# Kernel tuning notes

Measured on AMD Instinct MI355X. Metric: run time of the kernel, lower is better.

## Reference

```python
"""Hybrid post-norm decoder layer stack (DeepNorm residual scaling).

Each layer is ONE mixer sub-layer with three parallel branches fed by the same
residual-stream input x (already LayerNorm-ed by the previous layer's post-norm):
  A) mLSTM matrix memory (xLSTM), chunkwise-parallel with running-max stabiliser
  B) short gated depthwise width-3 causal convolution (LFM2 / Hymba style)
  C) 4-head cross-attention into 256 fixed memory tokens
One combined input projection supplies every branch's q/k/v/gates, a SiLU gate
path per branch and three per-channel sigmoid merge gates. Each branch is
projected to D_MODEL, the branches are merged by their sigmoid gates and summed,
then one output projection; x <- LayerNorm(alpha * x + sublayer(x)).

Inputs:  x (BATCH, SEQ, D_MODEL), mem (BATCH, MEM_LEN, D_MODEL), per-layer params
         stacked on a leading DEPTH axis.
Output:  (BATCH, SEQ, D_MODEL)
"""
import jax, jax.numpy as jnp
from jax import lax
import numpy as np

D_MODEL = 4096
BATCH = 4
SEQ = 2048
DEPTH = 1

MEM_LEN = 256
M_HEADS = 8
M_QK_DIM = 256
M_V_DIM = 512
M_QK = M_HEADS * M_QK_DIM
M_V = M_HEADS * M_V_DIM
CHUNK = 64
F_BIAS_LO = 3.0
F_BIAS_HI = 6.0
CONV_WIDTH = 2048
CONV_K = 3
X_HEADS = 4
X_HEAD_DIM = 512
X_W = X_HEADS * X_HEAD_DIM
N_BRANCH = 3
SPLIT_SIZES = (M_QK, M_QK, M_V, M_V, M_V, M_HEADS, M_HEADS,
               CONV_WIDTH, CONV_WIDTH, CONV_WIDTH, CONV_WIDTH,
               X_W, X_W, N_BRANCH * D_MODEL)
VALUE_SLOTS = (2, 9)
F_SLOT = 6
D_IN = sum(SPLIT_SIZES)
DEEPNORM_ALPHA = (2 * DEPTH) ** 0.25
DEEPNORM_BETA = (8 * DEPTH) ** -0.25
LN_EPS = 1e-5


def _layernorm(x, w, b):
    xf = x.astype(jnp.float32)
    mu = xf.mean(-1, keepdims=True)
    var = jnp.mean(jnp.square(xf - mu), -1, keepdims=True)
    return ((xf - mu) * lax.rsqrt(var + LN_EPS)).astype(x.dtype) * w + b


def _mlstm_chunk(carry, inp):
    c_st, n_st, m_st = carry
    q, k, v, ig, lf = inp
    L = q.shape[2]
    b = jnp.cumsum(lf, axis=-1)
    g = b[..., -1]
    causal = jnp.tril(jnp.ones((L, L), dtype=bool))
    log_d = jnp.where(causal, b[..., :, None] - b[..., None, :] + ig[..., None, :], -jnp.inf)
    m_inter = b + m_st[..., None]
    m_t = jnp.maximum(log_d.max(-1), m_inter)
    s = jnp.einsum('bhtk,bhjk->bhtj', q, k) * jnp.exp(log_d - m_t[..., None])
    inter = jnp.exp(m_inter - m_t)
    num = jnp.einsum('bhtj,bhjv->bhtv', s, v) + inter[..., None] * jnp.einsum('bhtk,bhkv->bhtv', q, c_st)
    den = s.sum(-1) + inter * jnp.einsum('bhtk,bhk->bht', q, n_st)
    h = num / jnp.maximum(jnp.abs(den), jnp.exp(-m_t))[..., None]
    w = g[..., None] - b + ig
    m_new = jnp.maximum(g + m_st, w.max(-1))
    decay = jnp.exp(g + m_st - m_new)
    wk = jnp.exp(w - m_new[..., None])[..., None] * k
    c_new = decay[..., None, None] * c_st + jnp.einsum('bhjk,bhjv->bhkv', wk, v)
    n_new = decay[..., None] * n_st + wk.sum(2)
    return (c_new, n_new, m_new), h


def _mlstm(q, k, v, i_pre, f_pre):
    Bsz, S, H, dk = q.shape
    dv = v.shape[-1]
    nc = S // CHUNK
    f32 = jnp.float32

    def to_chunks(t):
        t = t.astype(f32).reshape((Bsz, nc, CHUNK, H) + t.shape[3:])
        return jnp.moveaxis(jnp.moveaxis(t, 1, 0), 3, 2)

    qc = to_chunks(q) * (dk ** -0.5)
    kc, vc = to_chunks(k), to_chunks(v)
    ic = to_chunks(i_pre)
    fc = jax.nn.log_sigmoid(to_chunks(f_pre))
    init = (jnp.zeros((Bsz, H, dk, dv), f32), jnp.zeros((Bsz, H, dk), f32), jnp.zeros((Bsz, H), f32))
    _, hs = lax.scan(_mlstm_chunk, init, (qc, kc, vc, ic, fc))
    hs = jnp.moveaxis(jnp.moveaxis(hs, 0, 1), 3, 2)
    return hs.reshape(Bsz, S, H, dv)


def _layer(x, mem, w_in, b_in, conv_w, mh_norm_w, w_mem_kv, w_proj_m, w_proj_c, w_proj_x, w_out, ln_w, ln_b):
    Bsz, S, _ = x.shape
    u = x @ w_in + b_in
    idx = [int(t) for t in np.cumsum(SPLIT_SIZES)[:-1]]
    mq, mk, mv, mo, mz, mi, mf, cb, cc, cx, cz, xq, xz, gates = jnp.split(u, idx, axis=-1)

    hm = _mlstm(mq.reshape(Bsz, S, M_HEADS, M_QK_DIM), mk.reshape(Bsz, S, M_HEADS, M_QK_DIM),
                mv.reshape(Bsz, S, M_HEADS, M_V_DIM), mi, mf)
    mu = hm.mean(-1, keepdims=True)
    var = jnp.mean(jnp.square(hm - mu), -1, keepdims=True)
    hm = (hm - mu) * lax.rsqrt(var + LN_EPS)
    hm = hm.reshape(Bsz, S, M_V).astype(x.dtype) * mh_norm_w
    y_m = hm * jax.nn.sigmoid(mo) * jax.nn.silu(mz)

    conv_out = lax.conv_general_dilated(cc * cx, conv_w[:, None, :], window_strides=(1,),
                                        padding=[(CONV_K - 1, 0)],
                                        dimension_numbers=('NWC', 'WIO', 'NWC'),
                                        feature_group_count=CONV_WIDTH)
    y_c = cb * conv_out * jax.nn.silu(cz)

    kv = mem @ w_mem_kv
    k_mem, v_mem = jnp.split(kv, 2, axis=-1)
    q = xq.reshape(Bsz, S, X_HEADS, X_HEAD_DIM)
    k_mem = k_mem.reshape(Bsz, -1, X_HEADS, X_HEAD_DIM)
    v_mem = v_mem.reshape(Bsz, -1, X_HEADS, X_HEAD_DIM)
    scores = jnp.einsum('bshd,bmhd->bhsm', q, k_mem).astype(jnp.float32) * (X_HEAD_DIM ** -0.5)
    p = jax.nn.softmax(scores, axis=-1).astype(x.dtype)
    attn = jnp.einsum('bhsm,bmhd->bshd', p, v_mem).reshape(Bsz, S, X_W)
    y_x = attn * jax.nn.silu(xz)

    g_m, g_c, g_x = jnp.split(jax.nn.sigmoid(gates), N_BRANCH, axis=-1)
    merged = g_m * (y_m @ w_proj_m) + g_c * (y_c @ w_proj_c) + g_x * (y_x @ w_proj_x)
    out = merged @ w_out
    return _layernorm(DEEPNORM_ALPHA * x + out, ln_w, ln_b)


def setup_inputs(seed: int = 0) -> dict:
    key = jax.random.key(seed)
    ks = jax.random.split(key, 14)
    nrm = jax.random.normal
    beta = DEEPNORM_BETA
    col_scale = jnp.concatenate([jnp.full((s,), beta if i in VALUE_SLOTS else 1.0, jnp.float32)
                                 for i, s in enumerate(SPLIT_SIZES)])
    w_in = nrm(ks[0], (DEPTH, D_MODEL, D_IN), jnp.float32) * (D_MODEL ** -0.5) * col_scale
    f_off = sum(SPLIT_SIZES[:F_SLOT])
    b_in = 0.01 * nrm(ks[1], (DEPTH, D_IN), jnp.float32)
    b_in = b_in.at[:, f_off:f_off + M_HEADS].add(jnp.linspace(F_BIAS_LO, F_BIAS_HI, M_HEADS))
    conv_w = nrm(ks[2], (DEPTH, CONV_K, CONV_WIDTH), jnp.float32) * (CONV_K ** -0.5)
    mh_norm_w = 1.0 + 0.02 * nrm(ks[3], (DEPTH, M_V), jnp.float32)
    kv_scale = jnp.concatenate([jnp.ones((X_W,), jnp.float32), jnp.full((X_W,), beta, jnp.float32)])
    w_mem_kv = nrm(ks[4], (DEPTH, D_MODEL, 2 * X_W), jnp.float32) * (D_MODEL ** -0.5) * kv_scale
    w_proj_m = nrm(ks[5], (DEPTH, M_V, D_MODEL), jnp.float32) * (M_V ** -0.5) * beta
    w_proj_c = nrm(ks[6], (DEPTH, CONV_WIDTH, D_MODEL), jnp.float32) * (CONV_WIDTH ** -0.5) * beta
    w_proj_x = nrm(ks[7], (DEPTH, X_W, D_MODEL), jnp.float32) * (X_W ** -0.5) * beta
    w_out = nrm(ks[8], (DEPTH, D_MODEL, D_MODEL), jnp.float32) * (D_MODEL ** -0.5) * beta
    ln_w = 1.0 + 0.02 * nrm(ks[9], (DEPTH, D_MODEL), jnp.float32)
    ln_b = 0.02 * nrm(ks[10], (DEPTH, D_MODEL), jnp.float32)
    x = nrm(ks[11], (BATCH, SEQ, D_MODEL), jnp.float32)
    mem = nrm(ks[12], (BATCH, MEM_LEN, D_MODEL), jnp.float32)
    return {"x": x, "mem": mem, "w_in": w_in, "b_in": b_in, "conv_w": conv_w,
            "mh_norm_w": mh_norm_w, "w_mem_kv": w_mem_kv, "w_proj_m": w_proj_m,
            "w_proj_c": w_proj_c, "w_proj_x": w_proj_x, "w_out": w_out,
            "ln_w": ln_w, "ln_b": ln_b}


def reference(x, mem, w_in, b_in, conv_w, mh_norm_w, w_mem_kv, w_proj_m, w_proj_c, w_proj_x, w_out, ln_w, ln_b):
    for l in range(DEPTH):
        x = _layer(x, mem, w_in[l], b_in[l], conv_w[l], mh_norm_w[l], w_mem_kv[l],
                   w_proj_m[l], w_proj_c[l], w_proj_x[l], w_out[l], ln_w[l], ln_b[l])
    return x
```

## Files before the change

kernel.hip:

```cpp
#include <hip/hip_runtime.h>
#include <cstdio>
#include <cstdint>

#define LAS __attribute__((address_space(3)))
#define GAS __attribute__((address_space(1)))
typedef unsigned short bf16_t;
typedef short bf16x8 __attribute__((ext_vector_type(8)));
typedef float f32x4 __attribute__((ext_vector_type(4)));
typedef float f32x2 __attribute__((ext_vector_type(2)));
typedef unsigned u32x4 __attribute__((ext_vector_type(4)));
typedef unsigned u32x2 __attribute__((ext_vector_type(2)));

constexpr int NB = 4, SEQ = 2048, T = NB * SEQ, D = 4096;
constexpr int DIN = 40976, NU = 41216;
constexpr int MEMLEN = 256, TM = NB * MEMLEN;
constexpr int UQ = 0, UK = 2048, UV = 4096, UO = 8192, UZ = 12288, UCB = 16384, UCC = 18432, UCX = 20480, UCZ = 22528,
              UXQ = 24576, UXZ = 26624, UG = 28672, UI = 40960, UF = 40968;
constexpr float LN_EPS = 1e-5f;
constexpr float DN_ALPHA = 1.189207115002721f;

constexpr size_t MiB = 1u << 20;
constexpr size_t WS_CTL = 0, CTL_ZERO_BYTES = 1 * MiB;
constexpr size_t WS_BU = 1 * MiB;
constexpr size_t WS_XB = 2 * MiB;
constexpr size_t WS_MEMB = 66 * MiB;
constexpr size_t WS_WINT = 74 * MiB;
constexpr size_t WS_WKVT = 396 * MiB;
constexpr size_t WS_WPMT = 428 * MiB;
constexpr size_t WS_WPCXT = 460 * MiB;
constexpr size_t WS_WOT = 492 * MiB;
constexpr size_t WS_U = 524 * MiB;
constexpr size_t WS_KMEM = 1168 * MiB;
constexpr size_t WS_VT = 1172 * MiB;
constexpr size_t WS_SC = 1176 * MiB;
constexpr size_t WS_PB = 1208 * MiB;
constexpr size_t WS_HRAW = 1224 * MiB;
constexpr size_t WS_YM = 1288 * MiB;
constexpr size_t WS_YCX = 1352 * MiB;
constexpr size_t WS_MERGED = 1416 * MiB;
constexpr size_t WS_GB = 1480 * MiB;
constexpr size_t WS_END = 1672 * MiB;
constexpr int CW_BAR = 4096;

constexpr int RING_BYTES = 131072;
constexpr int LDSCTL_OFF = RING_BYTES, MISC_OFF = LDSCTL_OFF + 320;
constexpr int EPI_OFF = RING_BYTES + 1024, EPI_WAVE_BYTES = 16 * 144;
constexpr int LDS_BYTES = 163840;
static_assert(EPI_OFF + 8 * EPI_WAVE_BYTES <= LDS_BYTES, "LDS map");
constexpr int NWAVES = 8;

typedef __bf16 bf16x2_t __attribute__((ext_vector_type(2)));
__device__ __forceinline__ unsigned cvt_pk_bf16_asm(float lo, float hi) { unsigned r; asm("v_cvt_pk_bf16_f32 %0, %1, %2" : "=v"(r) : "v"(lo), "v"(hi)); return r; }
__device__ __forceinline__ unsigned cvt_pk_bf16(float lo, float hi) { const bf16x2_t v = __builtin_convertvector((f32x2){lo, hi}, bf16x2_t); return __builtin_bit_cast(unsigned, v); }
__device__ __forceinline__ float bf_lo(unsigned w) { return __uint_as_float(w << 16); }
__device__ __forceinline__ float bf_hi(unsigned w) { return __uint_as_float(w & 0xffff0000u); }
__device__ __forceinline__ float bf2f(bf16_t h) { return __uint_as_float(((unsigned)h) << 16); }
__device__ __forceinline__ float sigmoidf_(float x) { return __builtin_amdgcn_rcpf(1.0f + __expf(-x)); }
__device__ __forceinline__ float wave_sum(float v) {
#pragma unroll
    for (int o = 1; o < 64; o <<= 1) v += __shfl_xor(v, o);
    return v;
}
__device__ __forceinline__ float wave_max(float v) {
#pragma unroll
    for (int o = 1; o < 64; o <<= 1) v = fmaxf(v, __shfl_xor(v, o));
    return v;
}
#define LDS_WAIT() asm volatile("s_waitcnt lgkmcnt(0)" ::: "memory")
#define VM_WAIT() asm volatile("s_waitcnt vmcnt(0)" ::: "memory")

namespace pg8 {
constexpr int BM = 256, BK = 64, HALF = 128, HTB = HALF * BK * 2, STAGE_BYTES = 8 * HTB;
__host__ __device__ __forceinline__ int lds_byte(int r, int c) { const int st = (r >> 4) * 2 + (c >> 5), rr = r & 15, cc = c & 31, ob = rr * 64 + cc * 2; return st * 1024 + (ob ^ (((ob >> 9) & 1) << 5)); }
__host__ __device__ __forceinline__ void stage_rc(int b, int& R, int& C) { const int st = b / 1024, sb = b % 1024, swz = sb ^ (((sb >> 9) & 1) << 5); R = (st >> 1) * 16 + swz / 64; C = (st & 1) * 32 + (swz % 64) / 2; }
__host__ __device__ __forceinline__ int perm32(int rho) { const int n = rho >> 4, i = rho & 15; return 8 * (i >> 2) + 4 * n + (i & 3); }

struct Unit { unsigned A; unsigned B; int nt, pm, pn, kind; };

__device__ __forceinline__ bool tile_map(long L, int nM, int nN, int& pm, int& pn) {
    const int nwg = nM * nN; if (L >= nwg) return false;
    int wgid = (int)L; { const int q = nwg / 8, r = nwg % 8, xcd = wgid % 8, off = wgid / 8; wgid = (xcd < r ? xcd * (q + 1) : r * (q + 1) + (xcd - r) * q) + off; }
    const int nig = 8 * nN, gid = wgid / nig, fm = gid * 8, gsz = (nM - fm) < 8 ? (nM - fm) : 8;
    pm = fm + ((wgid % nig) % gsz); pn = (wgid % nig) / gsz; return true;
}

template <class Epi, class Sched, bool ALIGN_EPI, bool SP2, bool APACK, bool BPACK>
__device__ __forceinline__ void gemm_phase(LAS unsigned char* lds, const unsigned char* wsbase, const int lda, const int ldb, const Sched& S, const Epi& E) {
    const int tid = threadIdx.x, wid = __builtin_amdgcn_readfirstlane(tid >> 6), lane = tid & 63, wr = wid >> 2, wc = wid & 3, fr = lane & 15, fq = lane >> 4;
    unsigned voffA[2], voffB[2];
#pragma unroll
    for (int i = 0; i < 2; ++i) { int R, C; stage_rc(tid * 16 + i * 8192, R, C); const int Rb = Epi::PERM ? ((R & ~31) + perm32(R & 31)) : R;
        voffA[i] = APACK ? (unsigned)(tid * 16 + i * 8192) : (unsigned)(R * lda + C * 2); voffB[i] = BPACK ? (unsigned)(tid * 16 + i * 8192) : (unsigned)(Rb * ldb + C * 2); }
    const unsigned kstepA = APACK ? 16384u : (unsigned)(BK * 2), kstepB = BPACK ? 16384u : (unsigned)(BK * 2);
    const unsigned hstepA = APACK ? (unsigned)lda : (unsigned)(HALF * lda), hstepB = BPACK ? (unsigned)ldb : (unsigned)(HALF * ldb);
    const __amdgpu_buffer_rsrc_t rsrc = __builtin_amdgcn_make_buffer_rsrc((void*)wsbase, 0, 0xFFFFFFFFu, 0x00020000);
    const unsigned ldsw = (unsigned)wid * 1024u;
    const int aoff = lds_byte(wr * 64 + fr, fq * 8), boff = lds_byte(wc * 32 + fr, fq * 8);
#define PG8_SA(b, h) (((b) * 2 + (h)) * HTB)
#define PG8_SB(b, h) ((4 + (b) * 2 + (h)) * HTB)
#define PG8_STAGE(bufoff, goff, voff) do { _Pragma("unroll") for (int _i = 0; _i < 2; ++_i) \
        __builtin_amdgcn_raw_ptr_buffer_load_lds(rsrc, (LAS void*)(lds + (bufoff) + ldsw + _i * 8192), 16, (int)(voff)[_i], (int)(goff), 0, 0); } while (0)
// ... 162 lines not shown
        } else {
            XB_SPIN(xb_ld(&bar[XB_XGEN(b.x)]) == gen, bar);
            __builtin_amdgcn_fence(__ATOMIC_ACQUIRE, "agent");
            asm volatile("s_waitcnt vmcnt(0)" ::: "memory");
        }
    }
    __syncthreads();
}

struct Params {
    const float *x, *mem, *w_in, *b_in, *conv_w, *mh_norm_w, *w_mem_kv, *w_proj_m, *w_proj_c, *w_proj_x, *w_out, *ln_w, *ln_b;
    float* out; unsigned char* ws;
    int ph_lo, ph_hi;
};

__device__ __forceinline__ void transpose_item_pk(const float* src, size_t src_ld, int col0, int ncv, unsigned char* img, int ktiles, int n0, int k0, LAS unsigned* scr, int lane, int kdst_off = 0) {
    const float* sp = src + (size_t)k0 * src_ld + col0 + lane;
    if (ncv > 0) {
        float a[32], b[32];
#pragma unroll
        for (int i = 0; i < 32; ++i) { a[i] = 0.f; b[i] = 0.f; if (lane < ncv) { a[i] = __builtin_nontemporal_load(sp + (size_t)(2 * i) * src_ld); b[i] = __builtin_nontemporal_load(sp + (size_t)(2 * i + 1) * src_ld); } }
#pragma unroll
        for (int i = 0; i < 32; ++i) scr[i * 66 + lane] = cvt_pk_bf16_asm(a[i], b[i]);
    } else {
#pragma unroll 8
        for (int i = 0; i < 32; ++i) scr[i * 66 + lane] = 0u;
    }
    LDS_WAIT(); asm volatile("" ::: "memory");
    const int rr = lane >> 2, ch = lane & 3;
    unsigned char* blk = img + ((size_t)(2 * (n0 >> 8)) * ktiles + ((k0 + kdst_off) >> 6)) * PKB;
    const int wcs = (n0 >> 6) & 3;
#pragma unroll
    for (int sub = 0; sub < 8; ++sub) {
        const int grp = sub >> 2, np = (sub >> 1) & 1, k32 = sub & 1;
        const int nl = 32 * grp + 8 * (rr >> 2) + 4 * np + (rr & 3);
        const LAS unsigned* s = scr + (16 * k32 + 4 * ch) * 66 + nl;
        u32x4 o; o.x = s[0]; o.y = s[66]; o.z = s[132]; o.w = s[198];
        const int rho = 32 * wcs + 16 * np + rr;
        *(u32x4*)(blk + (size_t)grp * ktiles * PKB + pg8::lds_byte(rho, 32 * k32 + 8 * ch)) = o;
    }
    LDS_WAIT(); asm volatile("" ::: "memory");
}
__device__ __forceinline__ void cvt_item_pk(const float* src, unsigned char* img, int item, int lane) {
    const int rg = item >> 5, cg4 = item & 31, rr = lane >> 2, ch = lane & 3, row = rg * 16 + rr;
    f32x4 a[4], b[4];
#pragma unroll
    for (int q = 0; q < 4; ++q) { const int col = (cg4 * 4 + q) * 32 + 8 * ch;
        a[q] = __builtin_nontemporal_load((const f32x4*)(src + (size_t)row * 4096 + col)); b[q] = __builtin_nontemporal_load((const f32x4*)(src + (size_t)row * 4096 + col + 4)); }
#pragma unroll
    for (int q = 0; q < 4; ++q) { const int col = (cg4 * 4 + q) * 32 + 8 * ch;
        u32x4 o; o.x = cvt_pk_bf16_asm(a[q][0], a[q][1]); o.y = cvt_pk_bf16_asm(a[q][2], a[q][3]); o.z = cvt_pk_bf16_asm(b[q][0], b[q][1]); o.w = cvt_pk_bf16_asm(b[q][2], b[q][3]);
        *(u32x4*)(img + pk_off(row, col, 64)) = o; }
}
__device__ __forceinline__ void p0_prologue(const Params& p, LAS unsigned char* lds, int gw, int NGW, int wave, int lane) {
    LAS unsigned* scr = (LAS unsigned*)(lds + wave * 8448);
    unsigned char* ws = p.ws;
    constexpr int I_IN = 64 * 644, I_KV = 64 * 64, I_PM = 64 * 64, I_PC = 32 * 64, I_PX = 32 * 64, I_O = 64 * 64;
    constexpr int NITEMS = I_IN + I_KV + I_PM + I_PC + I_PX + I_O;
    for (int it = gw; it < NITEMS; it += NGW) {
        int r = it;
        if (r < I_IN) { const int kb = r / 644, nb = r % 644, n0 = nb * 64; int col0, ncv;
            if (n0 < 16384) { col0 = n0; ncv = 64; } else if (n0 < 40960) { col0 = n0 + 16; ncv = 64; } else if (n0 == 40960) { col0 = 16384; ncv = 16; } else { col0 = 0; ncv = 0; }
            transpose_item_pk(p.w_in, DIN, col0, ncv, ws + WS_WINT, 64, n0, kb * 64, scr, lane); continue; }
        r -= I_IN;
        if (r < I_KV) { transpose_item_pk(p.w_mem_kv, 4096, (r % 64) * 64, 64, ws + WS_WKVT, 64, (r % 64) * 64, (r / 64) * 64, scr, lane); continue; }
        r -= I_KV;
        if (r < I_PM) { transpose_item_pk(p.w_proj_m, 4096, (r % 64) * 64, 64, ws + WS_WPMT, 64, (r % 64) * 64, (r / 64) * 64, scr, lane); continue; }
        r -= I_PM;
        if (r < I_PC) { transpose_item_pk(p.w_proj_c, 4096, (r % 64) * 64, 64, ws + WS_WPCXT, 64, (r % 64) * 64, (r / 64) * 64, scr, lane); continue; }
        r -= I_PC;
        if (r < I_PX) { transpose_item_pk(p.w_proj_x, 4096, (r % 64) * 64, 64, ws + WS_WPCXT, 64, (r % 64) * 64, (r / 64) * 64, scr, lane, 2048); continue; }
        r -= I_PX;
        transpose_item_pk(p.w_out, 4096, (r % 64) * 64, 64, ws + WS_WOT, 64, (r % 64) * 64, (r / 64) * 64, scr, lane);
    }
    for (int it = gw; it < (T / 16) * 32; it += NGW) cvt_item_pk(p.x, ws + WS_XB, it, lane);
    for (int it = gw; it < (TM / 16) * 32; it += NGW) cvt_item_pk(p.mem, ws + WS_MEMB, it, lane);
    float* BU = (float*)(ws + WS_BU);
    for (int c = gw * 64 + lane; c < NU; c += NGW * 64) {
        float v = 0.f;
        if (c < 16384) v = p.b_in[c]; else if (c < 40960) v = p.b_in[c + 16]; else if (c < 40976) v = p.b_in[16384 + (c - 40960)];
        BU[c] = v;
    }
}

__device__ __forceinline__ int act_of(int c0) {
    if (c0 >= UXZ && c0 < UG) return 2;
    if (c0 >= UG && c0 < UI) return 1;
    return 0;
}
struct SchedP1 {
    int G, c; unsigned xb, memb, wint, wkvt;
    __device__ __forceinline__ bool next(int i, Unit& u) const {
        long L = (long)i * G + c;
        if (L < 5152) { pg8::tile_map(L, 32, 161, u.pm, u.pn); u.A = xb + (unsigned)u.pm * (unsigned)(128 * PKB); u.B = wint + (unsigned)u.pn * (unsigned)(128 * PKB); u.nt = 64; u.kind = 0; return true; }
        L -= 5152;
        if (L < 64) { u.pm = (int)L / 16; u.pn = (int)L % 16; u.A = memb + (unsigned)u.pm * (unsigned)(128 * PKB); u.B = wkvt + (unsigned)u.pn * (unsigned)(128 * PKB); u.nt = 64; u.kind = 1; return true; }
        return false;
    }
};
struct EpiP1 {
    static constexpr bool PERM = true, KEEP = false;
    bf16_t* U; const float* bU; bf16_t* KMEM; bf16_t* VT; LAS unsigned char* lds; bf16_t* GB;
    __device__ __forceinline__ void operator()(f32x4 (&acc)[2][2][4][2], const Unit& u, int wr, int wc, int fr, int fq) const {
        asm volatile("" : "+v"(fr), "+v"(fq));
#if defined(MK_PROBE_EPI_OFF)
        if (u.kind != 77) return;
#endif
        const int row0 = wr * 64 + fr, col0 = wc * 64 + 8 * fq;
        if (u.kind == 1 && u.pn >= 8) {
            bf16_t* vb = VT + (size_t)((u.pn - 8) * 256 + col0) * 1024 + u.pm * 256 + row0;
#pragma unroll
            for (int ai = 0; ai < 2; ++ai)
#pragma unroll
                for (int m = 0; m < 4; ++m)
#pragma unroll
                    for (int bj = 0; bj < 2; ++bj)
#pragma unroll
                        for (int n = 0; n < 2; ++n)
#pragma unroll
                            for (int j = 0; j < 4; j += 2) { const unsigned w = cvt_pk_bf16(acc[ai][bj][m][n][j], acc[ai][bj][m][n][j + 1]);
                                bf16_t* q = vb + (size_t)(bj * 32 + 4 * n + j) * 1024 + ai * 128 + m * 16;
                                q[0] = (bf16_t)(w & 0xffffu); q[1024] = (bf16_t)(w >> 16); }
            return;
        }
        bf16_t* base; int ldc; const float* bias; int act = 0; float sc = 1.f;
        if (u.kind == 0) { const int c0 = u.pn * 256; base = U + (size_t)u.pm * 256 * NU + c0; ldc = NU; bias = bU + c0; act = act_of(c0); if (c0 < UK) sc = 0.0625f;
            if (c0 >= UG && c0 < UI) { base = GB + ((size_t)((c0 - UG) >> 8) * T + (size_t)u.pm * 256) * 256; ldc = 256; } }
        else { base = KMEM + (size_t)u.pm * 256 * 2048 + u.pn * 256; ldc = 2048; bias = nullptr; }
        f32x4 bv[2][2];
#pragma unroll
        for (int bj = 0; bj < 2; ++bj)
#pragma unroll
            for (int n = 0; n < 2; ++n) bv[bj][n] = bias ? *(const f32x4*)(bias + col0 + bj * 32 + 4 * n) : (f32x4){0.f, 0.f, 0.f, 0.f};
        const int wid = wr * 4 + wc, lane = fr + 16 * fq;
        LAS unsigned char* stg = lds + EPI_OFF + wid * EPI_WAVE_BYTES;
        LAS unsigned char* wp = stg + fr * 144 + fq * 16;
        const LAS unsigned char* rp = stg + (lane >> 3) * 144 + (lane & 7) * 16;
        bf16_t* gp = base + (size_t)(wr * 64 + (lane >> 3)) * ldc + wc * 64 + (lane & 7) * 8;
#pragma unroll
        for (int ai = 0; ai < 2; ++ai)
#pragma unroll
            for (int m = 0; m < 4; ++m) {
#pragma unroll
                for (int bj = 0; bj < 2; ++bj) { f32x4 v0 = acc[ai][bj][m][0] + bv[bj][0], v1 = acc[ai][bj][m][1] + bv[bj][1];
                    if (act) {
#pragma unroll
                        for (int j = 0; j < 4; ++j) { const float s0 = sigmoidf_(v0[j]), s1 = sigmoidf_(v1[j]); v0[j] = (act == 1) ? s0 : v0[j] * s0; v1[j] = (act == 1) ? s1 : v1[j] * s1; } }
                    v0 = v0 * sc; v1 = v1 * sc;
                    u32x4 w; w.x = cvt_pk_bf16(v0[0], v0[1]); w.y = cvt_pk_bf16(v0[2], v0[3]); w.z = cvt_pk_bf16(v1[0], v1[1]); w.w = cvt_pk_bf16(v1[2], v1[3]);
                    *(LAS u32x4*)(wp + bj * 64) = w; }
// ... 265 lines not shown
        for (int j = 0; j < 16; ++j) { v[j] = v[j] - mean; q += (v[j][0] * v[j][0] + v[j][1] * v[j][1]) + (v[j][2] * v[j][2] + v[j][3] * v[j][3]); }
        const float rstd = 1.0f / sqrtf(wave_sum(q) * (1.0f / D) + LN_EPS);
#pragma unroll
        for (int j = 0; j < 16; ++j) { const f32x4 w = *((const f32x4*)p.ln_w + lane + 64 * j), b = *((const f32x4*)p.ln_b + lane + 64 * j); r[64 * j] = v[j] * rstd * w + b; }
    }
}

__device__ __forceinline__ void mlstm_naive(const Params& p, LAS unsigned char* lds, int unit, int wave, int lane) {
    const int s = unit & 7, h = (unit >> 3) & 7, b = unit >> 6;
    LAS float* part = (LAS float*)lds;
    LAS float* pden = part + 2 * 8 * 64;
    const bf16_t* Ub = (const bf16_t*)(p.ws + WS_U) + (size_t)(b * SEQ) * NU;
    bf16_t* HR = (bf16_t*)(p.ws + WS_HRAW) + (size_t)(b * SEQ) * 4096 + h * 512 + s * 64 + lane;
    float C[32], n[32];
#pragma unroll
    for (int d = 0; d < 32; ++d) { C[d] = 0.f; n[d] = 0.f; }
    float m = 0.f;
    for (int t = 0; t < SEQ; ++t) {
        const bf16_t* row = Ub + (size_t)t * NU;
        u32x4 kk[4], qq[4];
#pragma unroll
        for (int j = 0; j < 4; ++j) { kk[j] = *(const u32x4*)(row + UK + h * 256 + wave * 32 + 8 * j); qq[j] = *(const u32x4*)(row + UQ + h * 256 + wave * 32 + 8 * j); }
        const float vv = bf2f(row[UV + h * 512 + s * 64 + lane]);
        const float ig = bf2f(row[UI + h]), fp = bf2f(row[UF + h]);
        const float lf = fminf(fp, 0.f) - log1pf(__expf(-fabsf(fp)));
        const float mn = fmaxf(lf + m, ig), fd = __expf(lf + m - mn), iw = __expf(ig - mn);
        m = mn;
        float num = 0.f, den = 0.f;
#pragma unroll
        for (int j = 0; j < 4; ++j) {
            const unsigned kw[4] = {kk[j].x, kk[j].y, kk[j].z, kk[j].w}, qw[4] = {qq[j].x, qq[j].y, qq[j].z, qq[j].w};
#pragma unroll
            for (int e = 0; e < 4; ++e) {
                const int d = 8 * j + 2 * e;
                const float k0 = iw * bf_lo(kw[e]), k1 = iw * bf_hi(kw[e]), q0 = bf_lo(qw[e]), q1 = bf_hi(qw[e]);
                C[d] = fd * C[d] + k0 * vv; n[d] = fd * n[d] + k0; num += q0 * C[d]; den += q0 * n[d];
                C[d + 1] = fd * C[d + 1] + k1 * vv; n[d + 1] = fd * n[d + 1] + k1; num += q1 * C[d + 1]; den += q1 * n[d + 1];
            }
        }
        const int buf = t & 1;
        part[(buf * 8 + wave) * 64 + lane] = num; if (lane == 0) pden[buf * 8 + wave] = den;
        __syncthreads();
        if (wave == (t & 7)) {
            float nt_ = 0.f, dt_ = 0.f;
#pragma unroll
            for (int w = 0; w < 8; ++w) { nt_ += part[(buf * 8 + w) * 64 + lane]; dt_ += pden[buf * 8 + w]; }
            const float hv = nt_ / fmaxf(fabsf(dt_), __expf(-m));
            HR[(size_t)t * 4096] = (bf16_t)(cvt_pk_bf16(hv, 0.f) & 0xffffu);
        }
    }
    __syncthreads();
}

constexpr int ML_RS = 528, ML_VS = 160;
constexpr int ML_Q = 0, ML_K = 64 * ML_RS, ML_V = 2 * 64 * ML_RS, ML_VSC = ML_V + 64 * ML_VS, ML_CT = ML_VSC + 64 * ML_VS, ML_END = ML_CT + 80 * ML_RS;
static_assert(ML_END <= RING_BYTES, "mLSTM LDS map");
typedef short s16x4 __attribute__((ext_vector_type(4)));
__device__ __forceinline__ bf16x8 tr_pair(const LAS unsigned char* a0, const LAS unsigned char* a1) {
    const s16x4 lo = __builtin_amdgcn_ds_read_tr16_b64_v4i16((LAS s16x4*)a0), hi = __builtin_amdgcn_ds_read_tr16_b64_v4i16((LAS s16x4*)a1);
    return (bf16x8){lo[0], lo[1], lo[2], lo[3], hi[0], hi[1], hi[2], hi[3]};
}
constexpr int ML_TAB_BS = EPI_OFF, ML_TAB_CJ = EPI_OFF + 8192, ML_TAB_CM = EPI_OFF + 16384, ML_TAB_MST = EPI_OFF + 24576;
static_assert(ML_TAB_MST + 256 <= LDS_BYTES, "mLSTM gate tables");
__device__ __forceinline__ void mlstm_unit(const Params& p, LAS unsigned char* lds, int unit, int wave, int lane, int tid) {
    const int s = unit & 7, h = (unit >> 3) & 7, b = unit >> 6;
    const int g = lane >> 4, li = lane & 15, q4 = li >> 2, p4 = lane & 3;
    const int tt = wave >> 1, vh = wave & 1;
    const bf16_t* U = (const bf16_t*)(p.ws + WS_U) + (size_t)(b * SEQ) * NU;
    bf16_t* HR = (bf16_t*)(p.ws + WS_HRAW) + (size_t)(b * SEQ) * 4096 + h * 512 + s * 64;
    const int srow = tid >> 5, sch = tid & 31, vrow = tid >> 3, vch = tid & 7;
    LAS float* tBS = (LAS float*)(lds + ML_TAB_BS); LAS float* tCJ = (LAS float*)(lds + ML_TAB_CJ); LAS float* tCM = (LAS float*)(lds + ML_TAB_CM); LAS float* tMST = (LAS float*)(lds + ML_TAB_MST);
    if (tid < 64) {
        *(LAS u32x4*)(lds + ML_V + tid * ML_VS + 128) = (u32x4){0x3F80u, 0u, 0u, 0u}; *(LAS u32x4*)(lds + ML_V + tid * ML_VS + 144) = (u32x4){0u, 0u, 0u, 0u};
        *(LAS u32x4*)(lds + ML_VSC + tid * ML_VS + 128) = (u32x4){0u, 0u, 0u, 0u}; *(LAS u32x4*)(lds + ML_VSC + tid * ML_VS + 144) = (u32x4){0u, 0u, 0u, 0u};
    }
    for (int cc = wave; cc < SEQ / 64; cc += NWAVES) {
        const size_t tok = (size_t)(cc * 64 + lane);
        const float ig = bf2f(U[tok * NU + UI + h]), fp = bf2f(U[tok * NU + UF + h]);
        const float lf = fminf(fp, 0.f) - log1pf(__expf(-fabsf(fp)));
        float bs = lf;
#pragma unroll
        for (int o = 1; o < 64; o <<= 1) { const float t_ = __shfl_up(bs, o); if (lane >= o) bs += t_; }
        const float Cj = ig - bs; float cm = Cj;
#pragma unroll
        for (int o = 1; o < 64; o <<= 1) { const float t_ = __shfl_up(cm, o); if (lane >= o) cm = fmaxf(cm, t_); }
        tBS[cc * 64 + lane] = bs; tCJ[cc * 64 + lane] = Cj; tCM[cc * 64 + lane] = cm;
    }
    __syncthreads();
    if (tid == 0) { float m = 0.f; for (int c = 0; c < SEQ / 64; ++c) { tMST[c] = m; m = tBS[c * 64 + 63] + fmaxf(tCM[c * 64 + 63], m); } }
    f32x4 cacc[2][5];
#pragma unroll
    for (int a = 0; a < 2; ++a)
#pragma unroll
        for (int v = 0; v < 5; ++v) cacc[a][v] = (f32x4){0.f, 0.f, 0.f, 0.f};
    u32x4 rq[4], rk[4], rv;
#define ML_PREFETCH(c) do { const bf16_t* base_ = U + (size_t)((c) * 64) * NU; \
        _Pragma("unroll") for (int i_ = 0; i_ < 4; ++i_) { rq[i_] = *(const u32x4*)(base_ + (size_t)(srow + 16 * i_) * NU + UQ + h * 256 + sch * 8); \
                                                          rk[i_] = *(const u32x4*)(base_ + (size_t)(srow + 16 * i_) * NU + UK + h * 256 + sch * 8); } \
        rv = *(const u32x4*)(base_ + (size_t)vrow * NU + UV + h * 512 + s * 64 + vch * 8); } while (0)
#define ML_SB __builtin_amdgcn_sched_barrier(0)
#define ML_LDK(dst, jt) do { _Pragma("unroll") for (int ks_ = 0; ks_ < 8; ++ks_) dst[ks_] = *(const LAS bf16x8*)(lds + ML_K + (16 * (jt) + li) * ML_RS + g * 16 + ks_ * 64); } while (0)
#define ML_LDC(dst, vt) do { _Pragma("unroll") for (int ks_ = 0; ks_ < 8; ++ks_) dst[ks_] = *(const LAS bf16x8*)(lds + ML_CT + (16 * (vt) + li) * ML_RS + g * 16 + ks_ * 64); } while (0)
#define ML_MMA8(acc, A, B) do { _Pragma("unroll") for (int ks_ = 0; ks_ < 8; ++ks_) acc = __builtin_amdgcn_mfma_f32_16x16x32_bf16(A[ks_], B[ks_], acc, 0, 0, 0); } while (0)
    ML_PREFETCH(0);
    __syncthreads();
    const int tcol = 16 * tt + li;
    for (int c = 0; c < SEQ / 64; ++c) {
        const float mst = tMST[c], M63 = fmaxf(tCM[c * 64 + 63], mst), decay = __expf(mst - M63);
        const float Mt_t = fmaxf(tCM[c * 64 + tcol], mst), inter_t = __expf(mst - Mt_t), emt_t = __expf(-(tBS[c * 64 + tcol] + Mt_t));
#pragma unroll
        for (int a = 0; a < 2; ++a)
#pragma unroll
            for (int v = 0; v < 5; ++v) { u32x2 w; w.x = cvt_pk_bf16(cacc[a][v][0], cacc[a][v][1]); w.y = cvt_pk_bf16(cacc[a][v][2], cacc[a][v][3]);
                *(LAS u32x2*)(lds + ML_CT + (16 * v + li) * ML_RS + (16 * (2 * wave + a) + 4 * g) * 2) = w; }
#pragma unroll
        for (int i = 0; i < 4; ++i) { *(LAS u32x4*)(lds + ML_Q + (srow + 16 * i) * ML_RS + sch * 16) = rq[i]; *(LAS u32x4*)(lds + ML_K + (srow + 16 * i) * ML_RS + sch * 16) = rk[i]; }
// ... 59 lines not shown
        ML_SB;
        bf16x8 Dk[2], Dv[5];
#pragma unroll
        for (int a = 0; a < 2; ++a) { const LAS unsigned char* ad = lds + ML_K + (32 + 8 * g + q4) * ML_RS + (16 * (2 * wave + a) + 4 * p4) * 2; Dk[a] = tr_pair(ad, ad + 4 * ML_RS); }
#pragma unroll
        for (int v = 0; v < 5; ++v) { const LAS unsigned char* ad = lds + ML_VSC + (32 + 8 * g + q4) * ML_VS + (16 * v + 4 * p4) * 2; Dv[v] = tr_pair(ad, ad + 4 * ML_VS); }
#pragma unroll
        for (int v = 0; v < 5; ++v)
#pragma unroll
            for (int a = 0; a < 2; ++a) cacc[a][v] = __builtin_amdgcn_mfma_f32_16x16x32_bf16(Ck[a], Cv[v], cacc[a][v], 0, 0, 0);
        { const float den = __shfl(pacc[2][0], li);
          const float inv = 1.0f / fmaxf(fabsf(den), emt_t);
          bf16_t* hp = HR + (size_t)(c * 64 + tcol) * 4096 + 4 * g;
#pragma unroll
          for (int a = 0; a < 2; ++a) { u32x2 w; w.x = cvt_pk_bf16(pacc[a][0] * inv, pacc[a][1] * inv); w.y = cvt_pk_bf16(pacc[a][2] * inv, pacc[a][3] * inv);
              *(u32x2*)(hp + 16 * (2 * vh + a)) = w; } }
        ML_SB;
#pragma unroll
        for (int v = 0; v < 5; ++v)
#pragma unroll
            for (int a = 0; a < 2; ++a) cacc[a][v] = __builtin_amdgcn_mfma_f32_16x16x32_bf16(Dk[a], Dv[v], cacc[a][v], 0, 0, 0);
        __syncthreads();
    }
#undef ML_PREFETCH
#undef ML_SB
#undef ML_LDK
#undef ML_LDC
#undef ML_MMA8
}

__global__ void __launch_bounds__(NWAVES * 64, 2) mk_fwd(Params p) {
    extern __shared__ __attribute__((aligned(16))) unsigned char lds_raw[];
    LAS unsigned char* lds = (LAS unsigned char*)lds_raw;
    volatile LAS unsigned* MISC = (volatile LAS unsigned*)(lds + MISC_OFF);
    const int tid = threadIdx.x, lane = tid & 63, wave = __builtin_amdgcn_readfirstlane(tid >> 6);
    const int G = gridDim.x, bx = blockIdx.x;
    const int vcu = (G % 8 == 0) ? (bx % 8) * (G / 8) + bx / 8 : bx;
    const int gw = vcu * NWAVES + wave, NGW = G * NWAVES;
    unsigned char* ws = p.ws;
    unsigned* ctl = (unsigned*)(ws + WS_CTL);
    for (int u = tid; u < 1024 / 4; u += NWAVES * 64) ((LAS unsigned*)(lds + LDSCTL_OFF))[u] = 0u;
    __syncthreads();
    const bool one_launch = (p.ph_lo == 0 && p.ph_hi >= 8);
    XcdBarrier bar; bar.bar = ctl + CW_BAR; bar.x = 0; bar.st = nullptr;
    if (one_launch) bar = xcd_barrier_post(ctl + CW_BAR, MISC + 8);
    const int lo = p.ph_lo, hi = p.ph_hi;
#define IN(k) (lo <= (k) && (k) < hi)
#ifndef MK_DUP
#define MK_DUP -1
#endif
#define REP(k) for (int rep_ = 0; rep_ < ((MK_DUP) == (k) ? 2 : 1); ++rep_)
#define GRID_BAR() do { if (one_launch) xcd_barrier(bar); } while (0)

    if (IN(0)) { REP(0) p0_prologue(p, lds, gw, NGW, wave, lane); GRID_BAR(); }
    if (IN(1)) {
        SchedP1 S{G, bx, (unsigned)WS_XB, (unsigned)WS_MEMB, (unsigned)WS_WINT, (unsigned)WS_WKVT};
        EpiP1 E{(bf16_t*)(ws + WS_U), (const float*)(ws + WS_BU), (bf16_t*)(ws + WS_KMEM), (bf16_t*)(ws + WS_VT), lds, (bf16_t*)(ws + WS_GB)};
        REP(1) pg8::gemm_phase<EpiP1, SchedP1, true, true, true, true>(lds, ws, 64 * 16384, 64 * 16384, S, E);
        GRID_BAR();
    }
    if (IN(2)) {
        const int NATT = 128;
        const bool att = bx < NATT;
        for (int a = bx; a < NATT; a += G) {
            { SchedQK S{NATT, a, (unsigned)WS_U, (unsigned)WS_KMEM}; EpiSoftmax E{(bf16_t*)(ws + WS_PB), lds};
              pg8::gemm_phase<EpiSoftmax, SchedQK, true, true, false, false>(lds, ws, NU * 2, 4096, S, E); }
            VM_WAIT(); __syncthreads();
            { SchedPV S{NATT, a, (unsigned)WS_PB, (unsigned)WS_VT}; EpiPV E{(const bf16_t*)(ws + WS_U), (bf16_t*)(ws + WS_YCX)};
              pg8::gemm_phase<EpiPV, SchedPV, true, true, false, false>(lds, ws, 2048, 2048, S, E); }
        }
        {
            const int NIT = (T / 16) * 256, nidle = G > NATT ? G - NATT : 0;
            const int split = nidle ? NIT : 0;
            if (!att) conv_phase(p, (bx - NATT) * (NWAVES * 64) + tid, nidle * NWAVES * 64, 0, split);
            else { const int nb = G < NATT ? G : NATT; conv_phase(p, bx * (NWAVES * 64) + tid, nb * NWAVES * 64, split, NIT); }
        }
        __syncthreads();
        REP(9) for (int unit = vcu; unit < 256; unit += G) mlstm_unit(p, lds, unit, wave, lane, tid);
        GRID_BAR();
    }
    if (IN(3)) { REP(10) ym_phase(p, gw, NGW, lane); GRID_BAR(); }
    if (IN(5)) {
        SchedMerge S{G, bx, (unsigned)WS_YM, (unsigned)WS_YCX, (unsigned)WS_WPMT, (unsigned)WS_WPCXT};
        EpiMerge E{(const bf16_t*)(ws + WS_GB), ws + WS_MERGED};
        REP(5) pg8::gemm_phase<EpiMerge, SchedMerge, true, true, true, true>(lds, ws, 64 * 16384, 64 * 16384, S, E);
        GRID_BAR();
    }
    if (IN(6)) {
        SchedOut S{G, bx, (unsigned)WS_MERGED, (unsigned)WS_WOT}; EpiOut E{p.x, p.out};
        REP(6) pg8::gemm_phase<EpiOut, SchedOut, true, true, true, true>(lds, ws, 64 * 16384, 64 * 16384, S, E);
        GRID_BAR();
    }
    if (IN(7)) ln_phase(p, gw, NGW, lane);
#undef IN
#undef GRID_BAR
}

#ifndef MK_N_LAUNCHES
#define MK_N_LAUNCHES 1
#endif
extern "C" void kernel_launch(void* const* d_in, const int* in_sizes, int n_in, void* d_out, int out_size, void* d_ws, size_t ws_size, hipStream_t stream) {
    static int grid = 0;
    if (grid == 0) {
        if (n_in != 13 || out_size != T * D || ws_size < WS_END) { fprintf(stderr, "kernel_launch: unexpected shapes (n_in %d out %d ws %zu)\n", n_in, out_size, ws_size); grid = -1; return; }
        int dev = 0, cus = 0, per_cu = 0;
        if (hipGetDevice(&dev) != hipSuccess || hipDeviceGetAttribute(&cus, hipDeviceAttributeMultiprocessorCount, dev) != hipSuccess) { grid = -1; return; }
        if (hipFuncSetAttribute((const void*)mk_fwd, hipFuncAttributeMaxDynamicSharedMemorySize, LDS_BYTES) != hipSuccess) { fprintf(stderr, "kernel_launch: hipFuncSetAttribute failed\n"); grid = -1; return; }
        if (hipOccupancyMaxActiveBlocksPerMultiprocessor(&per_cu, (const void*)mk_fwd, NWAVES * 64, LDS_BYTES) != hipSuccess || per_cu < 1)
            fprintf(stderr, "kernel_launch: note: occupancy query reports %d\n", per_cu);
// ... 14 lines not shown
```

Measured before the change: 3.584 ms.

## Overlap tail GEMM tiles with weight transposition by splitting the prologue phase

Splits the prologue into two parts. The first converts x, mem, the memory K/V weights and the gate columns of w_in. The second converts the remaining weights and runs concurrently with the memory K/V GEMM and the last column block of the input-projection GEMM, both computed on 96 blocks. The bulk weight transposition is divided between busy and idle blocks in a 5:2 per-wave ratio. This removes the tail from the main GEMM schedule. The LDS map is also reorganised: control moves to the end, the mLSTM row stride is padded and its gate tables relocate. The cost is an extra grid barrier and a fixed work-split heuristic.

Result: no change. 3.518 ms, median of 2 (-1.8%).

```diff
diff --git a/kernel.hip b/kernel.hip
--- a/kernel.hip
+++ b/kernel.hip
@@ -43,10 +43,10 @@
 constexpr int CW_BAR = 4096;
 
 constexpr int RING_BYTES = 131072;
-constexpr int LDSCTL_OFF = RING_BYTES, MISC_OFF = LDSCTL_OFF + 320;
-constexpr int EPI_OFF = RING_BYTES + 1024, EPI_WAVE_BYTES = 16 * 144;
 constexpr int LDS_BYTES = 163840;
-static_assert(EPI_OFF + 8 * EPI_WAVE_BYTES <= LDS_BYTES, "LDS map");
+constexpr int LDSCTL_OFF = LDS_BYTES - 1024, MISC_OFF = LDSCTL_OFF + 320;
+constexpr int EPI_OFF = RING_BYTES, EPI_WAVE_BYTES = 16 * 144;
+static_assert(EPI_OFF + 8 * EPI_WAVE_BYTES <= LDSCTL_OFF, "LDS map");
 constexpr int NWAVES = 8;
 
 typedef __bf16 bf16x2_t __attribute__((ext_vector_type(2)));
@@ -315,19 +315,35 @@
         u32x4 o; o.x = cvt_pk_bf16_asm(a[q][0], a[q][1]); o.y = cvt_pk_bf16_asm(a[q][2], a[q][3]); o.z = cvt_pk_bf16_asm(b[q][0], b[q][1]); o.w = cvt_pk_bf16_asm(b[q][2], b[q][3]);
         *(u32x4*)(img + pk_off(row, col, 64)) = o; }
 }
-__device__ __forceinline__ void p0_prologue(const Params& p, LAS unsigned char* lds, int gw, int NGW, int wave, int lane) {
+__device__ __forceinline__ void p0a_prologue(const Params& p, LAS unsigned char* lds, int gw, int NGW, int wave, int lane) {
     LAS unsigned* scr = (LAS unsigned*)(lds + wave * 8448);
     unsigned char* ws = p.ws;
-    constexpr int I_IN = 64 * 644, I_KV = 64 * 64, I_PM = 64 * 64, I_PC = 32 * 64, I_PX = 32 * 64, I_O = 64 * 64;
-    constexpr int NITEMS = I_IN + I_KV + I_PM + I_PC + I_PX + I_O;
-    for (int it = gw; it < NITEMS; it += NGW) {
+    constexpr int I_KV = 64 * 64, I_G = 64 * 4;
+    for (int it = gw; it < I_KV + I_G; it += NGW) {
         int r = it;
-        if (r < I_IN) { const int kb = r / 644, nb = r % 644, n0 = nb * 64; int col0, ncv;
-            if (n0 < 16384) { col0 = n0; ncv = 64; } else if (n0 < 40960) { col0 = n0 + 16; ncv = 64; } else if (n0 == 40960) { col0 = 16384; ncv = 16; } else { col0 = 0; ncv = 0; }
-            transpose_item_pk(p.w_in, DIN, col0, ncv, ws + WS_WINT, 64, n0, kb * 64, scr, lane); continue; }
-        r -= I_IN;
         if (r < I_KV) { transpose_item_pk(p.w_mem_kv, 4096, (r % 64) * 64, 64, ws + WS_WKVT, 64, (r % 64) * 64, (r / 64) * 64, scr, lane); continue; }
         r -= I_KV;
+        { const int kb = r >> 2, nb = 640 + (r & 3), n0 = nb * 64;
+          transpose_item_pk(p.w_in, DIN, 16384, n0 == 40960 ? 16 : 0, ws + WS_WINT, 64, n0, kb * 64, scr, lane); }
+    }
+    for (int it = gw; it < (T / 16) * 32; it += NGW) cvt_item_pk(p.x, ws + WS_XB, it, lane);
+    for (int it = gw; it < (TM / 16) * 32; it += NGW) cvt_item_pk(p.mem, ws + WS_MEMB, it, lane);
+    float* BU = (float*)(ws + WS_BU);
+    for (int c = gw * 64 + lane; c < NU; c += NGW * 64) {
+        float v = 0.f;
+        if (c < 16384) v = p.b_in[c]; else if (c < 40960) v = p.b_in[c + 16]; else if (c < 40976) v = p.b_in[16384 + (c - 40960)];
+        BU[c] = v;
+    }
+}
+__device__ __forceinline__ void p0b_convert(const Params& p, LAS unsigned char* lds, int widx, int nw, int it_lo, int it_hi, int wave, int lane) {
+    LAS unsigned* scr = (LAS unsigned*)(lds + wave * 8448);
+    unsigned char* ws = p.ws;
+    constexpr int I_IN = 64 * 640, I_PM = 64 * 64, I_PC = 32 * 64, I_PX = 32 * 64;
+    for (int it = it_lo + widx; it < it_hi; it += nw) {
+        int r = it;
+        if (r < I_IN) { const int kb = r / 640, nb = r % 640, n0 = nb * 64; const int col0 = n0 < 16384 ? n0 : n0 + 16;
+            transpose_item_pk(p.w_in, DIN, col0, 64, ws + WS_WINT, 64, n0, kb * 64, scr, lane); continue; }
+        r -= I_IN;
         if (r < I_PM) { transpose_item_pk(p.w_proj_m, 4096, (r % 64) * 64, 64, ws + WS_WPMT, 64, (r % 64) * 64, (r / 64) * 64, scr, lane); continue; }
         r -= I_PM;
         if (r < I_PC) { transpose_item_pk(p.w_proj_c, 4096, (r % 64) * 64, 64, ws + WS_WPCXT, 64, (r % 64) * 64, (r / 64) * 64, scr, lane); continue; }
@@ -336,15 +352,9 @@
         r -= I_PX;
         transpose_item_pk(p.w_out, 4096, (r % 64) * 64, 64, ws + WS_WOT, 64, (r % 64) * 64, (r / 64) * 64, scr, lane);
     }
-    for (int it = gw; it < (T / 16) * 32; it += NGW) cvt_item_pk(p.x, ws + WS_XB, it, lane);
-    for (int it = gw; it < (TM / 16) * 32; it += NGW) cvt_item_pk(p.mem, ws + WS_MEMB, it, lane);
-    float* BU = (float*)(ws + WS_BU);
-    for (int c = gw * 64 + lane; c < NU; c += NGW * 64) {
-        float v = 0.f;
-        if (c < 16384) v = p.b_in[c]; else if (c < 40960) v = p.b_in[c + 16]; else if (c < 40976) v = p.b_in[16384 + (c - 40960)];
-        BU[c] = v;
-    }
-}
+}
+constexpr int P0B_ITEMS = 64 * 640 + 64 * 64 + 32 * 64 + 32 * 64 + 64 * 64;
+constexpr int NTAIL = 96;
 
 __device__ __forceinline__ int act_of(int c0) {
     if (c0 >= UXZ && c0 < UG) return 2;
@@ -352,13 +362,19 @@
     return 0;
 }
 struct SchedP1 {
-    int G, c; unsigned xb, memb, wint, wkvt;
+    int G, c; unsigned xb, wint;
     __device__ __forceinline__ bool next(int i, Unit& u) const {
-        long L = (long)i * G + c;
-        if (L < 5152) { pg8::tile_map(L, 32, 161, u.pm, u.pn); u.A = xb + (unsigned)u.pm * (unsigned)(128 * PKB); u.B = wint + (unsigned)u.pn * (unsigned)(128 * PKB); u.nt = 64; u.kind = 0; return true; }
-        L -= 5152;
-        if (L < 64) { u.pm = (int)L / 16; u.pn = (int)L % 16; u.A = memb + (unsigned)u.pm * (unsigned)(128 * PKB); u.B = wkvt + (unsigned)u.pn * (unsigned)(128 * PKB); u.nt = 64; u.kind = 1; return true; }
-        return false;
+        const long L = (long)i * G + c;
+        if (!pg8::tile_map(L, 32, 160, u.pm, u.pn)) return false;
+        u.A = xb + (unsigned)u.pm * (unsigned)(128 * PKB); u.B = wint + (unsigned)u.pn * (unsigned)(128 * PKB); u.nt = 64; u.kind = 0; return true;
+    }
+};
+struct SchedTail {
+    int c; unsigned xb, memb, wint, wkvt;
+    __device__ __forceinline__ bool next(int i, Unit& u) const {
+        if (i != 0 || c >= NTAIL) return false;
+        if (c < 64) { u.pm = c / 16; u.pn = c % 16; u.A = memb + (unsigned)u.pm * (unsigned)(128 * PKB); u.B = wkvt + (unsigned)u.pn * (unsigned)(128 * PKB); u.nt = 64; u.kind = 1; return true; }
+        u.pm = c - 64; u.pn = 160; u.A = xb + (unsigned)u.pm * (unsigned)(128 * PKB); u.B = wint + (unsigned)160 * (unsigned)(128 * PKB); u.nt = 64; u.kind = 0; return true;
     }
 };
 struct EpiP1 {
@@ -730,16 +746,15 @@
     __syncthreads();
 }
 
-constexpr int ML_RS = 528, ML_VS = 160;
+constexpr int ML_RS = 544, ML_VS = 160;
 constexpr int ML_Q = 0, ML_K = 64 * ML_RS, ML_V = 2 * 64 * ML_RS, ML_VSC = ML_V + 64 * ML_VS, ML_CT = ML_VSC + 64 * ML_VS, ML_END = ML_CT + 80 * ML_RS;
-static_assert(ML_END <= RING_BYTES, "mLSTM LDS map");
 typedef short s16x4 __attribute__((ext_vector_type(4)));
 __device__ __forceinline__ bf16x8 tr_pair(const LAS unsigned char* a0, const LAS unsigned char* a1) {
     const s16x4 lo = __builtin_amdgcn_ds_read_tr16_b64_v4i16((LAS s16x4*)a0), hi = __builtin_amdgcn_ds_read_tr16_b64_v4i16((LAS s16x4*)a1);
     return (bf16x8){lo[0], lo[1], lo[2], lo[3], hi[0], hi[1], hi[2], hi[3]};
 }
-constexpr int ML_TAB_BS = EPI_OFF, ML_TAB_CJ = EPI_OFF + 8192, ML_TAB_CM = EPI_OFF + 16384, ML_TAB_MST = EPI_OFF + 24576;
-static_assert(ML_TAB_MST + 256 <= LDS_BYTES, "mLSTM gate tables");
+constexpr int ML_TAB_BS = ML_END, ML_TAB_CJ = ML_END + 8192, ML_TAB_CM = ML_END + 16384, ML_TAB_MST = ML_END + 24576;
+static_assert(ML_END % 16 == 0 && ML_TAB_MST + 256 <= LDSCTL_OFF, "mLSTM LDS map");
 __device__ __forceinline__ void mlstm_unit(const Params& p, LAS unsigned char* lds, int unit, int wave, int lane, int tid) {
     const int s = unit & 7, h = (unit >> 3) & 7, b = unit >> 6;
     const int g = lane >> 4, li = lane & 15, q4 = li >> 2, p4 = lane & 3;
@@ -905,9 +920,27 @@
 #define REP(k) for (int rep_ = 0; rep_ < ((MK_DUP) == (k) ? 2 : 1); ++rep_)
 #define GRID_BAR() do { if (one_launch) xcd_barrier(bar); } while (0)
 
-    if (IN(0)) { REP(0) p0_prologue(p, lds, gw, NGW, wave, lane); GRID_BAR(); }
+    if (IN(0)) {
+        p0a_prologue(p, lds, gw, NGW, wave, lane);
+        GRID_BAR();
+        const int nbusy = G > NTAIL ? NTAIL : 0;
+        const int wA = (G - nbusy) * NWAVES * 5, wB = nbusy * NWAVES * 2;
+        const int NA = nbusy ? (int)(((long)P0B_ITEMS * wA) / (wA + wB)) : P0B_ITEMS;
+        if (bx < nbusy || !nbusy) {
+            for (int a = bx; a < NTAIL; a += (nbusy ? NTAIL : G)) {
+                SchedTail S{a, (unsigned)WS_XB, (unsigned)WS_MEMB, (unsigned)WS_WINT, (unsigned)WS_WKVT};
+                EpiP1 E{(bf16_t*)(ws + WS_U), (const float*)(ws + WS_BU), (bf16_t*)(ws + WS_KMEM), (bf16_t*)(ws + WS_VT), lds, (bf16_t*)(ws + WS_GB)};
+                pg8::gemm_phase<EpiP1, SchedTail, true, true, true, true>(lds, ws, 64 * 16384, 64 * 16384, S, E);
+                __syncthreads();
+            }
+        }
+        if (!nbusy) p0b_convert(p, lds, gw, NGW, 0, P0B_ITEMS, wave, lane);
+        else if (bx < nbusy) p0b_convert(p, lds, bx * NWAVES + wave, nbusy * NWAVES, NA, P0B_ITEMS, wave, lane);
+        else p0b_convert(p, lds, (bx - nbusy) * NWAVES + wave, (G - nbusy) * NWAVES, 0, NA, wave, lane);
+        GRID_BAR();
+    }
     if (IN(1)) {
-        SchedP1 S{G, bx, (unsigned)WS_XB, (unsigned)WS_MEMB, (unsigned)WS_WINT, (unsigned)WS_WKVT};
+        SchedP1 S{G, bx, (unsigned)WS_XB, (unsigned)WS_WINT};
         EpiP1 E{(bf16_t*)(ws + WS_U), (const float*)(ws + WS_BU), (bf16_t*)(ws + WS_KMEM), (bf16_t*)(ws + WS_VT), lds, (bf16_t*)(ws + WS_GB)};
         REP(1) pg8::gemm_phase<EpiP1, SchedP1, true, true, true, true>(lds, ws, 64 * 16384, 64 * 16384, S, E);
         GRID_BAR();
```
